# Kernel tuning notes

Hardware: AMD Instinct MI355X
Metric: run time of the kernel (lower is better)

## Reference

```python
import math
import jax, jax.numpy as jnp
from jax import lax
import numpy as np

D_MODEL = 1024
BATCH = 2
SEQ = 8192
DEPTH = 4

N_META = 16
BLK = 128
PAD_LEAD = BLK - N_META
D_MIX = 2 * D_MODEL
N_MIXERS = 4
D_GROUP = D_MIX // N_MIXERS
HEAD_DIM = 64
N_HG = D_GROUP // HEAD_DIM

FOX_HEADS = N_HG
MLA_HEADS = N_HG
MLA_NOPE = HEAD_DIM
MLA_ROPE = 32
MLA_V = HEAD_DIM
MLA_Q_RANK = D_MODEL // 4
MLA_KV_RANK = D_MODEL // 8
DSA_HEADS = N_HG
DSA_KV = 2
IDX_HEADS = 8
IDX_DIM = 64
TOPK_MAX = 256
SWA_HEADS = N_HG
SWA_KV = 2
WINDOW = 128
REL_BUCKETS = 32
REL_MAX_DIST = 128
ROPE_BASE = 10000.0
LN_EPS = 1e-5
RMS_EPS = 1e-6
NEG = -1e30
ALPHA = (2 * DEPTH) ** 0.25
BETA = (8 * DEPTH) ** -0.25

IN_COLS = (
    ('a_q', FOX_HEADS * HEAD_DIM), ('a_k', FOX_HEADS * HEAD_DIM), ('a_v', FOX_HEADS * HEAD_DIM),
    ('a_f', FOX_HEADS), ('a_g', D_GROUP),
    ('b_cq', MLA_Q_RANK), ('b_ckv', MLA_KV_RANK), ('b_kr', MLA_ROPE), ('b_g', D_GROUP),
    ('c_q', DSA_HEADS * HEAD_DIM), ('c_k', DSA_KV * HEAD_DIM), ('c_v', DSA_KV * HEAD_DIM),
    ('c_iq', IDX_HEADS * IDX_DIM), ('c_ik', IDX_DIM), ('c_iw', IDX_HEADS), ('c_g', D_GROUP),
    ('d_q', SWA_HEADS * HEAD_DIM), ('d_k', SWA_KV * HEAD_DIM), ('d_v', SWA_KV * HEAD_DIM), ('d_g', D_GROUP),
)
VALUE_COLS = ('a_v', 'c_v', 'd_v')
D_IN = sum(s for _, s in IN_COLS)


def split_cols(h):
    out = {}
    off = 0
    for name, size in IN_COLS:
        out[name] = h[..., off:off + size]
        off += size
    return out


def layer_norm(x, g, b):
    xf = x.astype(jnp.float32)
    mu = jnp.mean(xf, axis=-1, keepdims=True)
    var = jnp.mean(jnp.square(xf - mu), axis=-1, keepdims=True)
    y = (xf - mu) * lax.rsqrt(var + LN_EPS) * g.astype(jnp.float32) + b.astype(jnp.float32)
    return y.astype(x.dtype)


def rms_norm(x, g):
    xf = x.astype(jnp.float32)
    y = xf * lax.rsqrt(jnp.mean(jnp.square(xf), axis=-1, keepdims=True) + RMS_EPS) * g.astype(jnp.float32)
    return y.astype(x.dtype)


def rope(x, pos):
    half = x.shape[-1] // 2
    freqs = ROPE_BASE ** (-jnp.arange(half, dtype=jnp.float32) / half)
    ang = pos.astype(jnp.float32)[:, None] * freqs[None, :]
    cos = jnp.cos(ang)[:, None, :]
    sin = jnp.sin(ang)[:, None, :]
    x1 = x[..., :half].astype(jnp.float32)
    x2 = x[..., half:].astype(jnp.float32)
    return jnp.concatenate([x1 * cos - x2 * sin, x1 * sin + x2 * cos], axis=-1).astype(x.dtype)


def t5_bucket(dist):
    n = jnp.maximum(dist, 0)
    max_exact = REL_BUCKETS // 2
    nf = jnp.maximum(n, 1).astype(jnp.float32)
    large = max_exact + (jnp.log(nf / max_exact) / math.log(REL_MAX_DIST / max_exact)
                         * (REL_BUCKETS - max_exact)).astype(jnp.int32)
    large = jnp.minimum(large, REL_BUCKETS - 1)
    return jnp.where(n < max_exact, n, large)


def causal_dense_attention(q, k, v, key_valid, scale, decay=None):
    B, P, H, _ = q.shape
    dv = v.shape[-1]
    nb = P // BLK
    kpos = jnp.arange(P)

    def one_block(i):
        start = i * BLK
        qb = lax.dynamic_slice_in_dim(q, start, BLK, axis=1)
        tpos = start + jnp.arange(BLK)
        logits = jnp.einsum('bqhd,bkhd->bhqk', qb, k, preferred_element_type=jnp.float32) * scale
        if decay is not None:
            cq = lax.dynamic_slice_in_dim(decay, start, BLK, axis=2)
            logits = logits + cq[..., None] - decay[:, :, None, :]
        mask = (kpos[None, :] <= tpos[:, None]) & key_valid[None, :]
        probs = jax.nn.softmax(jnp.where(mask, logits, NEG), axis=-1)
        return jnp.einsum('bhqk,bkhd->bqhd', probs.astype(v.dtype), v)

    out = lax.map(one_block, jnp.arange(nb))
    return jnp.transpose(out, (1, 0, 2, 3, 4)).reshape(B, P, H * dv)


def mla_attention(c_q, c_kv, k_rope, g_q, g_kv, w_uq, w_ukv, pos, key_valid):
    B, P, _ = c_q.shape
    q = (rms_norm(c_q, g_q) @ w_uq).reshape(B, P, MLA_HEADS, MLA_NOPE + MLA_ROPE)
    q = jnp.concatenate([q[..., :MLA_NOPE], rope(q[..., MLA_NOPE:], pos)], axis=-1)
    kv = (rms_norm(c_kv, g_kv) @ w_ukv).reshape(B, P, MLA_HEADS, MLA_NOPE + MLA_V)
    k_pe = jnp.broadcast_to(rope(k_rope[:, :, None, :], pos), (B, P, MLA_HEADS, MLA_ROPE))
    k = jnp.concatenate([kv[..., :MLA_NOPE], k_pe], axis=-1)
    v = kv[..., MLA_NOPE:]
    return causal_dense_attention(q, k, v, key_valid, (MLA_NOPE + MLA_ROPE) ** -0.5)


def dsa_sparse_attention(q, k, v, iq, ik, iw, key_valid, rel_bias_c, top_k):
    B, P, G, R, d = q.shape
    nb = P // BLK
    kpos = jnp.arange(P)
    gather = jax.vmap(lambda arr, idx: arr[idx])

    def one_block(i):
        start = i * BLK
        tpos = start + jnp.arange(BLK)
        qb = lax.dynamic_slice_in_dim(q, start, BLK, axis=1)
        iqb = lax.dynamic_slice_in_dim(iq, start, BLK, axis=1)
        iwb = lax.dynamic_slice_in_dim(iw, start, BLK, axis=1)
        s = jnp.einsum('bqhd,bkd->bqhk', iqb, ik, preferred_element_type=jnp.float32) * IDX_DIM ** -0.5
        score = jnp.einsum('bqhk,bqh->bqk', jax.nn.relu(s), iwb.astype(jnp.float32)) * IDX_HEADS ** -0.5
        adm = (kpos[None, :] <= tpos[:, None]) & key_valid[None, :]
        score = jnp.where(adm[None], score, NEG)
        _, idx = lax.top_k(score, top_k)
        k_sel = gather(k, idx)
        v_sel = gather(v, idx)
        logits = jnp.einsum('bqgrd,bqkgd->bgrqk', qb, k_sel, preferred_element_type=jnp.float32) * d ** -0.5
        bias = rel_bias_c[t5_bucket(tpos[None, :, None] - idx)].astype(jnp.float32)
        bias = bias.reshape(B, BLK, top_k, G, R).transpose(0, 3, 4, 1, 2)
        sel_ok = (idx <= tpos[None, :, None]) & key_valid[idx]
        logits = jnp.where(sel_ok[:, None, None], logits + bias, NEG)
        probs = jax.nn.softmax(logits, axis=-1)
        return jnp.einsum('bgrqk,bqkgd->bqgrd', probs.astype(v.dtype), v_sel)

    out = lax.map(one_block, jnp.arange(nb))
    return jnp.transpose(out, (1, 0, 2, 3, 4, 5)).reshape(B, P, G * R * d)


def sliding_window_sink_attention(q, k, v, key_valid, rel_bias_d, sinks):
    B, P, G, R, d = q.shape
    nb = P // BLK
    qb = q.reshape(B, nb, BLK, G, R, d)
    kb = k.reshape(B, nb, BLK, G, d)
    vb = v.reshape(B, nb, BLK, G, d)
    zero = jnp.zeros_like(kb[:, :1])
    kk = jnp.concatenate([jnp.concatenate([zero, kb[:, :-1]], axis=1), kb], axis=2)
    vv = jnp.concatenate([jnp.concatenate([zero, vb[:, :-1]], axis=1), vb], axis=2)
    qi = jnp.arange(BLK)
    kj = jnp.arange(2 * BLK)
    dist = BLK + qi[:, None] - kj[None, :]
    kabs = (jnp.arange(nb)[:, None] - 1) * BLK + kj[None, :]
    kval = (kabs >= 0) & key_valid[jnp.clip(kabs, 0, P - 1)]
    mask = ((dist >= 0) & (dist < WINDOW))[None] & kval[:, None, :]
    bias = rel_bias_d[t5_bucket(dist)].astype(jnp.float32)
    bias = bias.reshape(BLK, 2 * BLK, G, R).transpose(2, 3, 0, 1)
    logits = jnp.einsum('bnqgrd,bnkgd->bngrqk', qb, kk, preferred_element_type=jnp.float32) * d ** -0.5 + bias
    logits = jnp.where(mask[None, :, None, None], logits, NEG)
    sink = sinks.astype(jnp.float32).reshape(G, R)[None, None, :, :, None, None]
    m = jnp.maximum(jnp.max(logits, axis=-1, keepdims=True), sink)
    e = jnp.exp(logits - m)
    probs = e / (jnp.sum(e, axis=-1, keepdims=True) + jnp.exp(sink - m))
    out = jnp.einsum('bngrqk,bnkgd->bnqgrd', probs.astype(v.dtype), vv)
    return out.reshape(B, P, G * R * d)


def hybrid_layer(x, pos, key_valid, rel_bias, top_k, w_in, b_f, g_q, g_kv, w_uq, w_ukv, sinks, w_out, ln_g, ln_b):
    B, P, _ = x.shape
    h = split_cols(x @ w_in)
    qa = h['a_q'].reshape(B, P, FOX_HEADS, HEAD_DIM)
    ka = h['a_k'].reshape(B, P, FOX_HEADS, HEAD_DIM)
    va = h['a_v'].reshape(B, P, FOX_HEADS, HEAD_DIM)
    logf = jax.nn.log_sigmoid(h['a_f'].astype(jnp.float32) + b_f.astype(jnp.float32))
    decay = jnp.transpose(jnp.cumsum(logf, axis=1), (0, 2, 1))
    out_a = causal_dense_attention(qa, ka, va, key_valid, HEAD_DIM ** -0.5, decay)
    out_b = mla_attention(h['b_cq'], h['b_ckv'], h['b_kr'], g_q, g_kv, w_uq, w_ukv, pos, key_valid)
    rc = DSA_HEADS // DSA_KV
    out_c = dsa_sparse_attention(
        h['c_q'].reshape(B, P, DSA_KV, rc, HEAD_DIM),
        h['c_k'].reshape(B, P, DSA_KV, HEAD_DIM),
        h['c_v'].reshape(B, P, DSA_KV, HEAD_DIM),
        h['c_iq'].reshape(B, P, IDX_HEADS, IDX_DIM), h['c_ik'], h['c_iw'],
        key_valid, rel_bias[:, :DSA_HEADS], top_k)
    rd = SWA_HEADS // SWA_KV
    out_d = sliding_window_sink_attention(
        h['d_q'].reshape(B, P, SWA_KV, rd, HEAD_DIM),
        h['d_k'].reshape(B, P, SWA_KV, HEAD_DIM),
        h['d_v'].reshape(B, P, SWA_KV, HEAD_DIM),
        key_valid, rel_bias[:, DSA_HEADS:], sinks)
    mixed = jnp.concatenate([
        out_a * jax.nn.silu(h['a_g']), out_b * jax.nn.silu(h['b_g']),
        out_c * jax.nn.silu(h['c_g']), out_d * jax.nn.silu(h['d_g'])], axis=-1)
    y = mixed @ w_out
    return layer_norm(ALPHA * x + y, ln_g, ln_b)


def setup_inputs(seed: int = 0) -> dict:
    key = jax.random.key(seed)
    ks = jax.random.split(key, 16)
    f32 = jnp.float32
    col_scale = jnp.asarray(np.concatenate(
        [np.full((s,), BETA if name in VALUE_COLS else 1.0, dtype=np.float32) for name, s in IN_COLS]))
    ukv_scale = jnp.concatenate([jnp.ones((MLA_HEADS, MLA_NOPE), f32),
                                 jnp.full((MLA_HEADS, MLA_V), BETA, f32)], axis=-1).reshape(-1)
    return {
        'x': jax.random.normal(ks[0], (BATCH, SEQ, D_MODEL), f32),
        'meta_tokens': jax.random.normal(ks[1], (N_META, D_MODEL), f32),
        'ln0_g': 1.0 + 0.02 * jax.random.normal(ks[2], (D_MODEL,), f32),
        'ln0_b': 0.02 * jax.random.normal(ks[3], (D_MODEL,), f32),
        'rel_bias': 0.5 * jax.random.normal(ks[4], (REL_BUCKETS, DSA_HEADS + SWA_HEADS), f32),
        'w_in': jax.random.normal(ks[5], (DEPTH, D_MODEL, D_IN), f32) * D_MODEL ** -0.5 * col_scale,
        'b_f': 1.0 + 0.1 * jax.random.normal(ks[6], (DEPTH, FOX_HEADS), f32),
        'mla_gq': 1.0 + 0.02 * jax.random.normal(ks[7], (DEPTH, MLA_Q_RANK), f32),
        'mla_gkv': 1.0 + 0.02 * jax.random.normal(ks[8], (DEPTH, MLA_KV_RANK), f32),
        'w_uq': jax.random.normal(ks[9], (DEPTH, MLA_Q_RANK, MLA_HEADS * (MLA_NOPE + MLA_ROPE)), f32) * MLA_Q_RANK ** -0.5,
        'w_ukv': jax.random.normal(ks[10], (DEPTH, MLA_KV_RANK, MLA_HEADS * (MLA_NOPE + MLA_V)), f32) * MLA_KV_RANK ** -0.5 * ukv_scale,
        'sinks': 0.5 * jax.random.normal(ks[11], (DEPTH, SWA_HEADS), f32),
        'w_out': jax.random.normal(ks[12], (DEPTH, D_MIX, D_MODEL), f32) * D_MIX ** -0.5 * BETA,
        'ln_g': 1.0 + 0.02 * jax.random.normal(ks[13], (DEPTH, D_MODEL), f32),
        'ln_b': 0.02 * jax.random.normal(ks[14], (DEPTH, D_MODEL), f32),
    }


def reference(x, meta_tokens, ln0_g, ln0_b, rel_bias, w_in, b_f, mla_gq, mla_gkv, w_uq, w_ukv, sinks, w_out, ln_g, ln_b):
    B, S, D = x.shape
# ... rest of the reference not shown
```

## Files before the change

kernel.hip:

```cpp
#include <hip/hip_runtime.h>
#include <hip/hip_cooperative_groups.h>
#include <cstdio>
namespace cg = cooperative_groups;

#define DI __device__ __forceinline__
typedef __attribute__((ext_vector_type(8))) short bf16x8;
typedef __attribute__((ext_vector_type(16))) float f32x16;
typedef __attribute__((ext_vector_type(4))) float f32x4;
typedef __attribute__((ext_vector_type(2))) float f32x2;
typedef __attribute__((ext_vector_type(2))) __bf16 bf2_t;
typedef __attribute__((ext_vector_type(4))) unsigned u32x4;
typedef __attribute__((ext_vector_type(2))) unsigned u32x2;
typedef unsigned short u16;
#define MFMA32(a, b, c) __builtin_amdgcn_mfma_f32_32x32x16_bf16((a), (b), (c), 0, 0, 0)

constexpr int NB = 2, PP = 8448, PV = 8320, LEAD = 112, DM = 1024, MT = NB * PP, SEQ = 8192;
constexpr int LDH = 5376, NIN = 6144;
constexpr int HQ_A = 0, HK_A = 512, HG_A = 1024, HCQ_B = 1536, HCKV_B = 1792, HG_B = 1920, HQ_C = 2432, HK_C = 2944, HV_C = 3072,
              HIQ_C = 3200, HG_C = 3712, HQ_D = 4224, HK_D = 4736, HG_D = 4864;
constexpr int D_IN = 6128;
constexpr float LOG2E = 1.4426950408889634f;
constexpr float NEGL = -1e30f;
constexpr float ALPHA = 1.681792830507429f;
constexpr int LDS_JOB = 135168;
constexpr int LDS_BYTES = LDS_JOB + 64;
constexpr int GEMM_STAGE = 55296;
constexpr int NTHREADS = 512;
#define REP_P1 1
#define REP_P2 1
#define REP_P3 1
#define SC_FOX 1.0f
#define SC_MLA 1.0f
#define SC_SWA 1.0f
#define SC_DSA 1.0f

struct Params {
  const float *x, *meta, *ln0_g, *ln0_b, *rel_bias, *w_in, *b_f, *gq, *gkv, *w_uq, *w_ukv, *sinks, *w_out, *ln_g, *ln_b;
  float* out;
  u16 *Wt_in, *Wt_out, *Wt_uq, *Wt_ukv;
  u16 *H, *Xb, *Mix, *VtA, *VtD, *VtB, *Qm, *Km, *Kpe, *IK, *IDX;
  float *R, *LOGF, *CUM, *IW, *ROPE;
  unsigned* ctr;
  unsigned* bar;
};

DI unsigned pk2(float a, float b) { f32x2 v = {a, b}; return __builtin_bit_cast(unsigned, __builtin_convertvector(v, bf2_t)); }
DI float bf_lo(unsigned u) { return __uint_as_float(u << 16); }
DI float bf_hi(unsigned u) { return __uint_as_float(u & 0xffff0000u); }
DI int opaque_tid() { int t = threadIdx.x; asm volatile("" : "+v"(t)); return t; }
DI int crow(int i, int h) { return (i & 3) + 8 * (i >> 2) + 4 * h; }
DI float wsum(float v) { for (int o = 32; o > 0; o >>= 1) v += __shfl_xor(v, o); return v; }
DI float wmax(float v) { for (int o = 32; o > 0; o >>= 1) v = fmaxf(v, __shfl_xor(v, o)); return v; }
DI int wsumi(int v) { for (int o = 32; o > 0; o >>= 1) v += __shfl_xor(v, o); return v; }
DI float silu(float g) { return g / (1.f + __expf(-g)); }
DI float dot2(unsigned a, unsigned b, float c) { return __builtin_amdgcn_fdot2_f32_bf16(__builtin_bit_cast(bf2_t, a), __builtin_bit_cast(bf2_t, b), c, false); }
template <int CTRL> DI float dpp_add(float v) { return v + __int_as_float(__builtin_amdgcn_mov_dpp(__float_as_int(v), CTRL, 0xF, 0xF, true)); }
DI int t5_bucket(int n) {
  if (n < 16) return n;
  int lg = 16 + (int)(logf((float)n / 16.f) / logf(8.f) * 16.f);
  return lg < 31 ? lg : 31;
}

DI int next_job(unsigned* ctr, char* lds, int& pending, int njobs) {
  int* sj = (int*)(lds + LDS_JOB);
  __syncthreads();
  if (threadIdx.x == 0) *sj = pending;
  __syncthreads();
  const int j = *sj;
  if (threadIdx.x == 0 && j < njobs) pending = (int)atomicAdd(ctr, 1u);
  return j;
}

template <bool SWAP, class Epi>
DI void gemm_tile(const u16* __restrict__ A, int lda, const u16* __restrict__ Bw, int ldb, int K, char* lds, Epi epi) {
  const int tid = opaque_tid(), lane = tid & 63, w = tid >> 6, r = lane & 31, h = lane >> 5;
  const int wm = w & 3, wn = w >> 2;
  f32x16 acc[2][2];
#pragma unroll
  for (int a = 0; a < 2; ++a)
#pragma unroll
    for (int b = 0; b < 2; ++b)
#pragma unroll
      for (int i = 0; i < 16; ++i) acc[a][b][i] = 0.f;
  const int lrow = tid >> 3, lkc = tid & 7;
  u32x4 ra0[4], rb0[2], ra1[4], rb1[2];
  const u16* ap = A + (size_t)lrow * lda + lkc * 8;
  const u16* bp = Bw + (size_t)lrow * ldb + lkc * 8;
  const int nk = K >> 6;
  auto gload = [&](int kt, u32x4* ra, u32x4* rb) {
#pragma unroll
    for (int j = 0; j < 4; ++j) ra[j] = *(const u32x4*)(ap + (size_t)(64 * j) * lda + kt * 64);
#pragma unroll
    for (int j = 0; j < 2; ++j) rb[j] = *(const u32x4*)(bp + (size_t)(64 * j) * ldb + kt * 64);
  };
  auto lstore = [&](int st, const u32x4* ra, const u32x4* rb) {
    char* base = lds + st * GEMM_STAGE;
#pragma unroll
    for (int j = 0; j < 4; ++j) *(u32x4*)(base + ((lrow + 64 * j) * 72 + lkc * 8) * 2) = ra[j];
#pragma unroll
    for (int j = 0; j < 2; ++j) *(u32x4*)(base + 36864 + ((lrow + 64 * j) * 72 + lkc * 8) * 2) = rb[j];
  };
  auto compute = [&](int st) {
    const char* as = lds + st * GEMM_STAGE;
    const char* bs = as + 36864;
#pragma unroll
    for (int ks = 0; ks < 4; ++ks) {
      bf16x8 af[2], bfr[2];
#pragma unroll
      for (int mi = 0; mi < 2; ++mi) af[mi] = *(const bf16x8*)(as + ((wm * 64 + mi * 32 + r) * 72 + ks * 16 + 8 * h) * 2);
#pragma unroll
      for (int ni = 0; ni < 2; ++ni) bfr[ni] = *(const bf16x8*)(bs + ((wn * 64 + ni * 32 + r) * 72 + ks * 16 + 8 * h) * 2);
#pragma unroll
      for (int mi = 0; mi < 2; ++mi)
#pragma unroll
        for (int ni = 0; ni < 2; ++ni) {
          if (SWAP) acc[mi][ni] = MFMA32(bfr[ni], af[mi], acc[mi][ni]);
          else acc[mi][ni] = MFMA32(af[mi], bfr[ni], acc[mi][ni]);
        }
    }
  };
  gload(0, ra0, rb0);
  lstore(0, ra0, rb0);
  gload(1, ra1, rb1);
  __syncthreads();
  for (int kt = 0; kt < nk; kt += 2) {
    if (kt + 2 < nk) gload(kt + 2, ra0, rb0);
    compute(0);
    lstore(1, ra1, rb1);
    __syncthreads();
    if (kt + 3 < nk) gload(kt + 3, ra1, rb1);
    compute(1);
    if (kt + 2 < nk) lstore(0, ra0, rb0);
    __syncthreads();
  }
#pragma unroll
// ... 561 lines not shown
          }
        }
      }
      tmax = fmaxf(tmax, __shfl_xor(tmax, 32));
      const float mn = fmaxf(m, tmax);
      const float alpha = __builtin_amdgcn_exp2f(m - mn);
      const bool resc = __any(m != mn);
      m = mn;
      f32x2 ps2 = {0.f, 0.f};
      const f32x2 mnv = {mn, mn};
      const f32x2 scx = rawpath ? sc2v : (f32x2){1.f, 1.f};
#pragma unroll
      for (int kr = 0; kr < 2; ++kr)
#pragma unroll
        for (int i = 0; i < 16; i += 2) {
          f32x2 v2 = {s[kr][i], s[kr][i + 1]};
          v2 = v2 * scx - mnv;
          f32x2 p2 = {__builtin_amdgcn_exp2f(v2[0]), __builtin_amdgcn_exp2f(v2[1])};
          s[kr][i] = p2[0]; s[kr][i + 1] = p2[1];
          ps2 += p2;
        }
      const float ps = ps2[0] + ps2[1];
      lsum = lsum * alpha + ps;
      if (resc)
#pragma unroll
      for (int d = 0; d < 2; ++d)
#pragma unroll
        for (int i = 0; i < 16; ++i) o[d][i] *= alpha;
#pragma unroll
      for (int kr = 0; kr < 2; ++kr) {
#pragma unroll
        for (int s2 = 0; s2 < 2; ++s2) {
          u32x4 pp = {pk2(s[kr][8 * s2], s[kr][8 * s2 + 1]), pk2(s[kr][8 * s2 + 2], s[kr][8 * s2 + 3]),
                      pk2(s[kr][8 * s2 + 4], s[kr][8 * s2 + 5]), pk2(s[kr][8 * s2 + 6], s[kr][8 * s2 + 7])};
          bf16x8 pf = __builtin_bit_cast(bf16x8, pp);
#pragma unroll
          for (int d = 0; d < 2; ++d) o[d] = MFMA32(__builtin_bit_cast(bf16x8, vfr[kr][s2][d]), pf, o[d]);
        }
      }
    }
    if (more) lstore(st ^ 1);
    if (MODE == 0) {
      if (more) {
        const float enext = (cnext - cref) * LOG2E;
        const bool okl = (qn * kmx * sc2 - enext) <= (m - 40.f);
        const bool okw = __all(okl);
        if (lane == 0) stopf[(kt & 1) * 8 + w] = okw ? 1 : 0;
      }
    }
    __syncthreads();
    if (MODE == 0) {
      if (more) {
        const int* sf = stopf + (kt & 1) * 8;
        if (sf[0] & sf[1] & sf[2] & sf[3] & sf[4] & sf[5] & sf[6] & sf[7]) break;
      }
    }
  }
  lsum += __shfl_xor(lsum, 32);
  float f;
  if (MODE == 2) {
    const float s2 = p.sinks[l * 8 + head] * LOG2E;
    const float mf = fmaxf(m, s2);
    const float em = __builtin_amdgcn_exp2f(m - mf);
    f = em / (lsum * em + __builtin_amdgcn_exp2f(s2 - mf));
  } else {
    f = lsum > 0.f ? 1.f / lsum : 0.f;
  }
  f *= (MODE == 0 ? SC_FOX : (MODE == 1 ? SC_MLA : SC_SWA));
  u16* mp = p.Mix + tokq * 2048 + (MODE == 0 ? 0 : (MODE == 1 ? 512 : 1536)) + head * 64;
#pragma unroll
  for (int d = 0; d < 2; ++d)
#pragma unroll
    for (int g = 0; g < 4; ++g) {
      const int dd = d * 32 + 8 * g + 4 * h;
      u32x2 gv = *(const u32x2*)(gptr + dd);
      float g0 = silu(bf_lo(gv[0])), g1 = silu(bf_hi(gv[0])), g2 = silu(bf_lo(gv[1])), g3 = silu(bf_hi(gv[1]));
      u32x2 ov = {pk2(o[d][4 * g] * f * g0, o[d][4 * g + 1] * f * g1), pk2(o[d][4 * g + 2] * f * g2, o[d][4 * g + 3] * f * g3)};
      *(u32x2*)(mp + dd) = ov;
    }
}

DI void dsa_job(const Params& p, int b, int tq0, char* lds) {
  const int tid = opaque_tid(), lane = tid & 63, w = tid >> 6;
  float* biasC = (float*)(lds + 81920);
  int* btab = (int*)(lds + 81920 + 1024);
  if (tid < 256) biasC[tid] = p.rel_bias[(tid >> 3) * 16 + (tid & 7)];
  if (tid < 128) btab[tid] = t5_bucket(tid);
  __syncthreads();
  char* wl = lds + w * 10240;
  float* Pl = (float*)wl;
  int* kid = (int*)(wl + 8192);
  const int tq = tq0 + w;
  const size_t tok = (size_t)b * PP + tq;
  const u16* Hb = p.H + (size_t)b * PP * LDH;
  int kk[4], ku[4];
  {
    u32x2 iv = *(const u32x2*)(p.IDX + tok * 256 + 4 * lane);
    kk[0] = iv[0] & 0xffff; kk[1] = iv[0] >> 16; kk[2] = iv[1] & 0xffff; kk[3] = iv[1] >> 16;
#pragma unroll
    for (int j = 0; j < 4; ++j) ku[j] = (kk[j] == 0xFFFF) ? LEAD : kk[j];
    u32x4 kv4 = {(unsigned)ku[0], (unsigned)ku[1], (unsigned)ku[2], (unsigned)ku[3]};
    ((u32x4*)kid)[lane] = kv4;
  }
  __builtin_amdgcn_wave_barrier();
  const int ksub = lane >> 4, g = (lane >> 3) & 1, dc = lane & 7;
  {
    u32x4 qr[4];
#pragma unroll
    for (int hh = 0; hh < 4; ++hh) qr[hh] = *(const u32x4*)(p.H + tok * LDH + HQ_C + (g * 4 + hh) * 64 + dc * 8);
    const u16* kb = Hb + HK_C + g * 64 + dc * 8;
    u32x4 kA[8], kB[8];
#pragma unroll
    for (int s = 0; s < 8; ++s) kA[s] = *(const u32x4*)(kb + (size_t)kid[4 * s + ksub] * LDH);
#pragma unroll 1
    for (int gp = 0; gp < 4; ++gp) {
#pragma unroll
      for (int s = 0; s < 8; ++s) kB[s] = *(const u32x4*)(kb + (size_t)kid[4 * ((2 * gp + 1) * 8 + s) + ksub] * LDH);
#pragma unroll
      for (int s = 0; s < 8; ++s) {
        const int slot = 4 * (2 * gp * 8 + s) + ksub;
        const u32x4 kv = kA[s];
        f32x4 a;
#pragma unroll
        for (int hh = 0; hh < 4; ++hh) {
          float t = dot2(kv[0], qr[hh][0], 0.f); t = dot2(kv[1], qr[hh][1], t); t = dot2(kv[2], qr[hh][2], t); t = dot2(kv[3], qr[hh][3], t);
          t = dpp_add<0xB1>(t); t = dpp_add<0x4E>(t); t = dpp_add<0x141>(t);
          a[hh] = t;
        }
        if (dc == 0) *(f32x4*)(Pl + slot * 8 + g * 4) = a;
      }
      if (gp < 3) {
#pragma unroll
        for (int s = 0; s < 8; ++s) kA[s] = *(const u32x4*)(kb + (size_t)kid[4 * ((2 * gp + 2) * 8 + s) + ksub] * LDH);
      }
#pragma unroll
      for (int s = 0; s < 8; ++s) {
        const int slot = 4 * ((2 * gp + 1) * 8 + s) + ksub;
        const u32x4 kv = kB[s];
        f32x4 a;
#pragma unroll
        for (int hh = 0; hh < 4; ++hh) {
          float t = dot2(kv[0], qr[hh][0], 0.f); t = dot2(kv[1], qr[hh][1], t); t = dot2(kv[2], qr[hh][2], t); t = dot2(kv[3], qr[hh][3], t);
          t = dpp_add<0xB1>(t); t = dpp_add<0x4E>(t); t = dpp_add<0x141>(t);
          a[hh] = t;
        }
        if (dc == 0) *(f32x4*)(Pl + slot * 8 + g * 4) = a;
      }
    }
  }
  __builtin_amdgcn_wave_barrier();
  float lg[4][8];
#pragma unroll
  for (int j = 0; j < 4; ++j) {
    const f32x4 v0 = *(const f32x4*)(Pl + (4 * lane + j) * 8), v1 = *(const f32x4*)(Pl + (4 * lane + j) * 8 + 4);
#pragma unroll
    for (int e = 0; e < 4; ++e) { lg[j][e] = v0[e]; lg[j][4 + e] = v1[e]; }
  }
  int bk[4];
#pragma unroll
  for (int j = 0; j < 4; ++j) { int dist = tq - ku[j]; bk[j] = (dist < 128) ? btab[dist & 127] : 31; }
#pragma unroll
  for (int hd = 0; hd < 8; ++hd) {
    float mx = NEGL;
#pragma unroll
    for (int j = 0; j < 4; ++j) {
      float v = lg[j][hd] * 0.125f + biasC[bk[j] * 8 + hd];
      v = (kk[j] == 0xFFFF) ? NEGL : v;
      lg[j][hd] = v;
      mx = fmaxf(mx, v);
    }
    mx = wmax(mx);
    float sm = 0.f;
#pragma unroll
    for (int j = 0; j < 4; ++j) { float e = __expf(lg[j][hd] - mx); lg[j][hd] = e; sm += e; }
    sm = wsum(sm);
    const float inv = 1.f / sm;
#pragma unroll
    for (int j = 0; j < 4; ++j) lg[j][hd] *= inv;
  }
#pragma unroll
  for (int j = 0; j < 4; ++j) {
    f32x4 v0 = {lg[j][0], lg[j][1], lg[j][2], lg[j][3]}, v1 = {lg[j][4], lg[j][5], lg[j][6], lg[j][7]};
    *(f32x4*)(Pl + (4 * lane + j) * 8) = v0;
    *(f32x4*)(Pl + (4 * lane + j) * 8 + 4) = v1;
  }
  __builtin_amdgcn_wave_barrier();
  const u16* vb = Hb + HV_C + g * 64 + dc * 8;
  f32x2 acc2[4][4];
#pragma unroll
  for (int hh = 0; hh < 4; ++hh)
#pragma unroll
    for (int e = 0; e < 4; ++e) { acc2[hh][e][0] = 0.f; acc2[hh][e][1] = 0.f; }
  u32x4 vA[8], vB[8];
#pragma unroll
  for (int s = 0; s < 8; ++s) vA[s] = *(const u32x4*)(vb + (size_t)kid[4 * s + ksub] * LDH);
#pragma unroll 1
  for (int gp = 0; gp < 4; ++gp) {
#pragma unroll
    for (int s = 0; s < 8; ++s) vB[s] = *(const u32x4*)(vb + (size_t)kid[4 * ((2 * gp + 1) * 8 + s) + ksub] * LDH);
#pragma unroll
    for (int s = 0; s < 8; ++s) {
      const int slot = 4 * (2 * gp * 8 + s) + ksub;
      const f32x4 pp = *(const f32x4*)(Pl + slot * 8 + g * 4);
      const u32x4 vv = vA[s];
#pragma unroll
      for (int hh = 0; hh < 4; ++hh) {
        const f32x2 ph = {pp[hh], pp[hh]};
#pragma unroll
        for (int e = 0; e < 4; ++e) {
          const f32x2 vf2 = {bf_lo(vv[e]), bf_hi(vv[e])};
          acc2[hh][e] += ph * vf2;
        }
      }
    }
    if (gp < 3) {
#pragma unroll
      for (int s = 0; s < 8; ++s) vA[s] = *(const u32x4*)(vb + (size_t)kid[4 * ((2 * gp + 2) * 8 + s) + ksub] * LDH);
    }
#pragma unroll
    for (int s = 0; s < 8; ++s) {
      const int slot = 4 * ((2 * gp + 1) * 8 + s) + ksub;
      const f32x4 pp = *(const f32x4*)(Pl + slot * 8 + g * 4);
      const u32x4 vv = vB[s];
#pragma unroll
      for (int hh = 0; hh < 4; ++hh) {
        const f32x2 ph = {pp[hh], pp[hh]};
#pragma unroll
        for (int e = 0; e < 4; ++e) {
          const f32x2 vf2 = {bf_lo(vv[e]), bf_hi(vv[e])};
          acc2[hh][e] += ph * vf2;
        }
      }
    }
  }
  float acc[4][8];
#pragma unroll
  for (int hh = 0; hh < 4; ++hh)
#pragma unroll
    for (int e = 0; e < 8; ++e) { float v = acc2[hh][e >> 1][e & 1]; v += __shfl_xor(v, 16); v += __shfl_xor(v, 32); acc[hh][e] = v; }
  if (ksub == 0) {
#pragma unroll
    for (int hh = 0; hh < 4; ++hh) {
      const int hd = g * 4 + hh;
      u32x4 gv = *(const u32x4*)(p.H + tok * LDH + HG_C + hd * 64 + dc * 8);
      u32x4 ov;
#pragma unroll
      for (int e = 0; e < 4; ++e) ov[e] = pk2(acc[hh][2 * e] * SC_DSA * silu(bf_lo(gv[e])), acc[hh][2 * e + 1] * SC_DSA * silu(bf_hi(gv[e])));
      *(u32x4*)(p.Mix + tok * 2048 + 1024 + hd * 64 + dc * 8) = ov;
    }
  }
}

DI void outproj_tile(const Params& p, int mt, int nt, char* lds) {
  const int tid = opaque_tid(), lane = tid & 63, w = tid >> 6, r = lane & 31, h = lane >> 5;
  const int wm = w & 3, wn = w >> 2;
  const int m0 = mt * 256;
  gemm_tile<true>(p.Mix + (size_t)m0 * 2048, 2048, p.Wt_out + (size_t)nt * 128 * 2048, 2048, 2048, lds, [&](int mi, int ni, const f32x16& a) {
    const int tok = m0 + wm * 64 + mi * 32 + r;
    float* rp = p.R + (size_t)tok * DM + nt * 128 + wn * 64 + ni * 32;
#pragma unroll
    for (int g = 0; g < 4; ++g) {
      f32x4 v = *(const f32x4*)(rp + 8 * g + 4 * h);
#pragma unroll
      for (int e = 0; e < 4; ++e) v[e] = ALPHA * v[e] + a[4 * g + e];
      *(f32x4*)(rp + 8 * g + 4 * h) = v;
    }
  });
}

DI void ln_rows(const Params& p, int l) {
  const int tid = opaque_tid(), lane = tid & 63, w = tid >> 6;
  const float* gg = l < 0 ? p.ln0_g : p.ln_g + l * DM;
  const float* bb = l < 0 ? p.ln0_b : p.ln_b + l * DM;
  for (int row = blockIdx.x * 8 + w; row < MT; row += gridDim.x * 8) {
    const int b = row / PP, t = row - b * PP;
    f32x4 v[4];
    if (l < 0) {
      const float* src = nullptr;
      if (t >= 128 && t < PV) src = p.x + ((size_t)b * SEQ + (t - 128)) * DM;
      else if (t >= LEAD && t < 128) src = p.meta + (size_t)(t - LEAD) * DM;
#pragma unroll
      for (int j = 0; j < 4; ++j) {
        if (src) v[j] = *(const f32x4*)(src + lane * 4 + 256 * j);
        else { v[j][0] = 0.f; v[j][1] = 0.f; v[j][2] = 0.f; v[j][3] = 0.f; }
      }
    } else {
#pragma unroll
      for (int j = 0; j < 4; ++j) v[j] = *(const f32x4*)(p.R + (size_t)row * DM + lane * 4 + 256 * j);
    }
    float s = 0.f;
#pragma unroll
    for (int j = 0; j < 4; ++j) s += v[j][0] + v[j][1] + v[j][2] + v[j][3];
    const float mu = wsum(s) * (1.f / DM);
    float q = 0.f;
#pragma unroll
    for (int j = 0; j < 4; ++j)
#pragma unroll
      for (int e = 0; e < 4; ++e) { float d = v[j][e] - mu; q += d * d; }
    const float rstd = rsqrtf(wsum(q) * (1.f / DM) + 1e-5f);
#pragma unroll
    for (int j = 0; j < 4; ++j) {
      const int c = lane * 4 + 256 * j;
      f32x4 g4 = *(const f32x4*)(gg + c), b4 = *(const f32x4*)(bb + c);
      f32x4 y;
#pragma unroll
      for (int e = 0; e < 4; ++e) y[e] = (v[j][e] - mu) * rstd * g4[e] + b4[e];
      if (l == 3) {
        if (t >= 128 && t < PV) *(f32x4*)(p.out + ((size_t)b * SEQ + (t - 128)) * DM + c) = y;
      } else {
        *(f32x4*)(p.R + (size_t)row * DM + c) = y;
        u32x2 yb = {pk2(y[0], y[1]), pk2(y[2], y[3])};
        *(u32x2*)(p.Xb + (size_t)row * DM + c) = yb;
      }
    }
  }
}

DI int map_in(int n) {
  if (n < 512) return n;
  if (n < 1024) return n;
  if (n < 1536) return 1544 + (n - 1024);
  if (n < 1792) return 2056 + (n - 1536);
  if (n < 1920) return 2312 + (n - 1792);
  if (n < 2432) return 2472 + (n - 1920);
  if (n < 2944) return 2984 + (n - 2432);
  if (n < 3072) return 3496 + (n - 2944);
  if (n < 3200) return 3624 + (n - 3072);
  if (n < 3712) return 3752 + (n - 3200);
  if (n < 4224) return 4336 + (n - 3712);
  if (n < 4736) return 4848 + (n - 4224);
  if (n < 4864) return 5360 + (n - 4736);
  if (n < 5376) return 5616 + (n - 4864);
  if (n < 5408) return 2440 + (n - 5376);
  if (n < 5472) return 4264 + (n - 5408);
  if (n < 5480) return 1536 + (n - 5472);
  if (n < 5488) return 4328 + (n - 5480);
  if (n < 5504) return -1;
  if (n < 6016) return 1024 + (n - 5504);
  return 5488 + (n - 6016);
}
DI void conv_tile(const Params& p, int l, int tI, char* lds) {
  const int tid = opaque_tid();
  float* tile = (float*)lds;
  {
    const float* src; const float* ksc = nullptr; u16* dst; int ldsrc, K, kind, kt, ntile;
    if (tI < 1536) { kind = 0; kt = tI / 96; ntile = tI % 96; src = p.w_in + (size_t)l * DM * D_IN; ldsrc = D_IN; K = DM; dst = p.Wt_in; }
    else if (tI < 2048) { int u = tI - 1536; kind = 1; kt = u / 16; ntile = u % 16; src = p.w_out + (size_t)l * 2048 * DM; ldsrc = DM; K = 2048; dst = p.Wt_out; }
    else if (tI < 2096) { int u = tI - 2048; kind = 2; kt = u / 12; ntile = u % 12; src = p.w_uq + (size_t)l * 256 * 768; ldsrc = 768; K = 256; dst = p.Wt_uq; ksc = p.gq + l * 256; }
    else { int u = tI - 2096; kind = 3; kt = u / 16; ntile = u % 16; src = p.w_ukv + (size_t)l * 128 * 1024; ldsrc = 1024; K = 128; dst = p.Wt_ukv; ksc = p.gkv + l * 128; }
    const int k0 = kt * 64, n0 = ntile * 64;
    {
      const int nn = tid & 63;
      const int n = n0 + nn;
      int sc;
      if (kind == 0) sc = map_in(n);
      else if (kind == 3) sc = (n < 512) ? ((n >> 6) * 128 + (n & 63)) : (((n - 512) >> 6) * 128 + 64 + (n & 63));
      else sc = n;
#pragma unroll
      for (int j = 0; j < 8; ++j) {
        const int kk = (tid >> 6) + 8 * j;
        float v = 0.f;
        if (sc >= 0) v = src[(size_t)(k0 + kk) * ldsrc + sc];
        if (ksc) v *= ksc[k0 + kk];
        tile[nn * 65 + kk] = v;
      }
    }
    __syncthreads();
    {
      const int nn = tid >> 3, kc = (tid & 7) * 8;
      const float* tp = tile + nn * 65 + kc;
      u32x4 ov = {pk2(tp[0], tp[1]), pk2(tp[2], tp[3]), pk2(tp[4], tp[5]), pk2(tp[6], tp[7])};
      *(u32x4*)(dst + (size_t)(n0 + nn) * K + k0 + kc) = ov;
    }
    __syncthreads();
  }
}
DI void conv_weights(const Params& p, int l, char* lds, int lo, int hi) {
  for (int tI = lo + blockIdx.x; tI < hi; tI += gridDim.x) conv_tile(p, l, tI, lds);
}
DI void rope_table(const Params& p) {
  const int gt = blockIdx.x * NTHREADS + threadIdx.x;
  for (int i = gt; i < PP * 16; i += gridDim.x * NTHREADS) {
    const int t = i >> 4, c = i & 15;
    const float freq = powf(10000.f, -(float)c / 16.f);
    const float ang = (float)(t - LEAD) * freq;
    float sn, cs;
    sincosf(ang, &sn, &cs);
    p.ROPE[(size_t)t * 32 + c] = cs;
    p.ROPE[(size_t)t * 32 + 16 + c] = sn;
  }
}


#define XB_TMO      128
#define XB_XCNT(j)  (256  + 64 * (j))
#define XB_XSUB(j)  (1280 + 64 * (j))
#define XB_XGEN(j)  (2304 + 64 * (j))
#define XB_TOP      3328
#define XB_TOPGEN   3392
#define XCD_BAR_WORDS 3456
#define XB_SPIN_CAP (1u << 18)
DI unsigned xb_ld(unsigned* p) { return __hip_atomic_load(p, __ATOMIC_RELAXED, __HIP_MEMORY_SCOPE_AGENT); }
DI unsigned xb_add(unsigned* p, unsigned v) { return __hip_atomic_fetch_add(p, v, __ATOMIC_RELAXED, __HIP_MEMORY_SCOPE_AGENT); }
DI unsigned xb_xcc_id() { return (unsigned)__builtin_amdgcn_s_getreg((3 << 11) | 20) & 0xFu; }
#define XB_SPIN(cond, bar) do { unsigned _sp = 0; while (cond) { __builtin_amdgcn_s_sleep(1); \
    if ((++_sp & 255u) == 0u) { if (xb_ld(&(bar)[XB_TMO])) break; if (_sp > XB_SPIN_CAP) { atomicAdd(&(bar)[XB_TMO], 1u); break; } } } } while (0)
struct XcdBarrier { unsigned* bar; unsigned x; volatile unsigned* st; };
DI XcdBarrier xcd_barrier_post(unsigned* bar, volatile unsigned* st) {
  XcdBarrier b; b.bar = bar; b.x = xb_xcc_id(); b.st = st;
  if (threadIdx.x == 0) (void)xb_add(&bar[XB_XCNT(b.x)], 1u);
  return b;
}
DI void xcd_barrier_complete(unsigned* bar, unsigned x, unsigned& nloc, unsigned& nx) {
  const unsigned G = gridDim.x * gridDim.y * gridDim.z;
  unsigned sum, cnt, mine, sp = 0u;
  for (;;) {
    sum = 0u; cnt = 0u; mine = 0u;
#pragma unroll
    for (unsigned j = 0; j < 16; ++j) { const unsigned c = xb_ld(&bar[XB_XCNT(j)]); sum += c; cnt += (c > 0u) ? 1u : 0u; mine = (j == x) ? c : mine; }
    if (sum == G) break;
    __builtin_amdgcn_s_sleep(1);
    if ((++sp & 255u) == 0u) { if (xb_ld(&bar[XB_TMO])) break; if (sp > XB_SPIN_CAP) { atomicAdd(&bar[XB_TMO], 1u); break; } }
  }
  nloc = mine > 0u ? mine : 1u; nx = cnt > 0u ? cnt : 1u;
}
DI void xcd_barrier(const XcdBarrier& b) {
  asm volatile("s_waitcnt vmcnt(0)" ::: "memory");
  __syncthreads();
  if (threadIdx.x == 0) {
    unsigned* bar = b.bar;
    __builtin_amdgcn_s_waitcnt(0);
    unsigned nloc = b.st[0], nx = b.st[1];
    if (nloc == 0u) { xcd_barrier_complete(bar, b.x, nloc, nx); b.st[0] = nloc; b.st[1] = nx; }
    const unsigned old = xb_add(&bar[XB_XSUB(b.x)], 1u);
    const unsigned gen = old / nloc;
    if (old + 1u == (gen + 1u) * nloc) {
      __builtin_amdgcn_fence(__ATOMIC_RELEASE, "agent");
      asm volatile("s_waitcnt vmcnt(0)" ::: "memory");
      const unsigned og = xb_add(&bar[XB_TOP], 1u);
      const unsigned tg = og / nx;
      if (og + 1u == (tg + 1u) * nx) xb_add(&bar[XB_TOPGEN], 1u);
      else XB_SPIN(xb_ld(&bar[XB_TOPGEN]) == tg, bar);
      __builtin_amdgcn_fence(__ATOMIC_ACQUIRE, "agent");
      xb_add(&bar[XB_XGEN(b.x)], 1u);
      asm volatile("s_waitcnt vmcnt(0)" ::: "memory");
    } else {
      XB_SPIN(xb_ld(&bar[XB_XGEN(b.x)]) == gen, bar);
      __builtin_amdgcn_fence(__ATOMIC_ACQUIRE, "agent");
      asm volatile("s_waitcnt vmcnt(0)" ::: "memory");
    }
  }
  __syncthreads();
}

__global__ void __launch_bounds__(NTHREADS) mega(Params p) {
  extern __shared__ __attribute__((aligned(16))) char lds[];
  cg::grid_group grid = cg::this_grid();
  ln_rows(p, -1);
  conv_weights(p, 0, lds, 0, 2128);
  rope_table(p);
  if (blockIdx.x == 0) {
    if (threadIdx.x < 256) p.ctr[threadIdx.x] = 0u;
    for (int i = threadIdx.x; i < XCD_BAR_WORDS; i += NTHREADS) p.bar[i] = 0u;
  }
  volatile unsigned* xst = (volatile unsigned*)(lds + LDS_JOB + 16);
  if (threadIdx.x == 0) { xst[0] = 0u; xst[1] = 0u; }
  grid.sync();
  const XcdBarrier xb = xcd_barrier_post(p.bar, xst);
  for (int l = 0; l < 4; ++l) {
    for (int rep = 0; rep < REP_P1; ++rep) {
      for (int j = blockIdx.x; j < 66 * 48; j += gridDim.x) inproj_tile(p, l, j / 48, j % 48, lds);
      xcd_barrier(xb);
    }
    for (int rep = 0; rep < REP_P2; ++rep) {
      constexpr int NTK = 2 * 2052, NUP = 66 * 14, NJ = NTK + NUP + 16;
      int pending = 0;
      if (threadIdx.x == 0) pending = (int)atomicAdd(p.ctr + l * 2 + 8 * rep, 1u);
      for (;;) {
        const int j = next_job(p.ctr + l * 2 + 8 * rep, lds, pending, NJ);
        if (j >= NJ) break;
        if (j < 16) {
          cumsum_job(p, j, lds);
        } else if (j < 16 + NTK) {
          const int jj = j - 16;
          const int b = jj & 1, q = 2051 - (jj >> 1);
          topk_job(p, b, LEAD + 4 * q, lds);
        } else {
          const int u = j - 16 - NTK;
          upproj_tile(p, u / 14, u % 14, lds);
        }
      }
      xcd_barrier(xb);
    }
    for (int rep = 0; rep < REP_P3; ++rep) {
      constexpr int ND = 1056, NS = 528, NC = 2 * 1026, NJ = ND + NS + NC;
      int pending = 0;
      if (threadIdx.x == 0) pending = (int)atomicAdd(p.ctr + l * 2 + 1 + 8 * rep, 1u);
      for (;;) {
        const int j = next_job(p.ctr + l * 2 + 1 + 8 * rep, lds, pending, NJ);
        if (j >= NJ) break;
        if (j < ND) {
          const int qu = 32 - (j >> 5), rem = j & 31, kind = rem >> 4, b = (rem >> 3) & 1, head = rem & 7;
          if (kind == 0) attn_unit<64, 0>(p, l, b, head, qu, lds);
          else attn_unit<96, 1>(p, l, b, head, qu, lds);
        } else if (j < ND + NS) {
          const int u = j - ND;
          attn_unit<64, 2>(p, l, (u >> 3) & 1, u & 7, u >> 4, lds);
        } else {
          const int u = j - ND - NS;
          dsa_job(p, u & 1, LEAD + 8 * (u >> 1), lds);
        }
      }
      xcd_barrier(xb);
    }
    {
      const int NJ = 528 + (l < 3 ? 1616 : 0);
      int pending = 0;
      if (threadIdx.x == 0) pending = (int)atomicAdd(p.ctr + 16 + l, 1u);
      for (;;) {
        const int j = next_job(p.ctr + 16 + l, lds, pending, NJ);
        if (j >= NJ) break;
        if (j < 528) {
          outproj_tile(p, j >> 3, j & 7, lds);
        } else {
          const int f = j - 528;
          conv_tile(p, l + 1, f < 1536 ? f : f + 512, lds);
        }
      }
    }
    xcd_barrier(xb);
    ln_rows(p, l);
    if (l < 3) { conv_weights(p, l + 1, lds, 1536, 2048); xcd_barrier(xb); }
  }
}

extern "C" void kernel_launch(void* const* d_in, const int* in_sizes, int n_in, void* d_out, int out_size, void* d_ws, size_t ws_size,
                              hipStream_t stream) {
  static int grid = 0;
  if (grid == 0) {
    int dev = 0, cus = 0, per_cu = 0;
    hipGetDevice(&dev);
    hipDeviceGetAttribute(&cus, hipDeviceAttributeMultiprocessorCount, dev);
    if (hipFuncSetAttribute((const void*)mega, hipFuncAttributeMaxDynamicSharedMemorySize, LDS_BYTES) != hipSuccess) { fprintf(stderr, "hipFuncSetAttribute failed\n"); grid = -1; return; }
    hipOccupancyMaxActiveBlocksPerMultiprocessor(&per_cu, (const void*)mega, NTHREADS, LDS_BYTES);
    if (per_cu < 1) { fprintf(stderr, "occupancy query: %d\n", per_cu); grid = -1; return; }
    grid = cus * per_cu;
  }
  if (grid < 0) return;
  size_t off = 0;
  auto take = [&](size_t bytes) { size_t o = off; off += (bytes + 255) & ~(size_t)255; return (char*)d_ws + o; };
  Params p{};
  p.x = (const float*)d_in[0]; p.meta = (const float*)d_in[1]; p.ln0_g = (const float*)d_in[2]; p.ln0_b = (const float*)d_in[3];
  p.rel_bias = (const float*)d_in[4]; p.w_in = (const float*)d_in[5]; p.b_f = (const float*)d_in[6]; p.gq = (const float*)d_in[7];
  p.gkv = (const float*)d_in[8]; p.w_uq = (const float*)d_in[9]; p.w_ukv = (const float*)d_in[10]; p.sinks = (const float*)d_in[11];
  p.w_out = (const float*)d_in[12]; p.ln_g = (const float*)d_in[13]; p.ln_b = (const float*)d_in[14];
  p.out = (float*)d_out;
  p.ctr = (unsigned*)take(1024);
  p.bar = (unsigned*)take(XCD_BAR_WORDS * 4);
  p.Wt_in = (u16*)take((size_t)NIN * DM * 2);
  p.Wt_out = (u16*)take((size_t)DM * 2048 * 2);
  p.Wt_uq = (u16*)take((size_t)768 * 256 * 2);
  p.Wt_ukv = (u16*)take((size_t)1024 * 128 * 2);
  p.H = (u16*)take((size_t)MT * LDH * 2);
  p.Mix = (u16*)take((size_t)MT * 2048 * 2);
  p.Xb = p.Mix;
  p.VtA = (u16*)take((size_t)NB * 512 * PP * 2);
  p.VtD = (u16*)take((size_t)NB * 128 * PP * 2);
  p.R = (float*)take((size_t)MT * DM * 4);
  p.IDX = (u16*)take((size_t)MT * 256 * 2);
  p.IK = (u16*)take((size_t)MT * 64 * 2);
  p.Kpe = (u16*)take((size_t)MT * 32 * 2);
  p.IW = (float*)take((size_t)MT * 8 * 4);
  p.LOGF = (float*)take((size_t)NB * 8 * PP * 4);
  p.CUM = (float*)take((size_t)NB * 8 * PP * 4);
  p.ROPE = (float*)take((size_t)PP * 32 * 4);
  if (off > ws_size) { fprintf(stderr, "workspace too small: need %zu have %zu\n", off, ws_size); return; }
  {
    char* ob = (char*)d_out;
    p.Qm = (u16*)ob; ob += (size_t)MT * 768 * 2;
    p.Km = (u16*)ob; ob += (size_t)MT * 512 * 2;
    p.VtB = (u16*)ob; ob += (size_t)NB * 512 * PP * 2;
    if ((size_t)(ob - (char*)d_out) > (size_t)out_size * 4) { fprintf(stderr, "d_out too small for scratch\n"); return; }
  }
  hipMemsetAsync(p.ctr, 0, 1024 + XCD_BAR_WORDS * 4, stream);
  void* args[] = {&p};
  hipError_t e = hipLaunchCooperativeKernel((const void*)mega, dim3(grid), dim3(NTHREADS), args, LDS_BYTES, stream);
  if (e != hipSuccess) fprintf(stderr, "cooperative launch failed: %s (grid %d)\n", hipGetErrorString(e), grid);
}
```

Baseline: 6.929 ms.

## Use MFMA for DSA scores, faster wave reductions, restructure out-proj and weight conversion

```diff
diff --git a/kernel.hip b/kernel.hip
--- a/kernel.hip
+++ b/kernel.hip
@@ -22,7 +22,7 @@
 constexpr float LOG2E = 1.4426950408889634f;
 constexpr float NEGL = -1e30f;
 constexpr float ALPHA = 1.681792830507429f;
-constexpr int LDS_JOB = 135168;
+constexpr int LDS_JOB = 147456;
 constexpr int LDS_BYTES = LDS_JOB + 64;
 constexpr int GEMM_STAGE = 55296;
 constexpr int NTHREADS = 512;
@@ -49,8 +49,21 @@
 DI float bf_hi(unsigned u) { return __uint_as_float(u & 0xffff0000u); }
 DI int opaque_tid() { int t = threadIdx.x; asm volatile("" : "+v"(t)); return t; }
 DI int crow(int i, int h) { return (i & 3) + 8 * (i >> 2) + 4 * h; }
-DI float wsum(float v) { for (int o = 32; o > 0; o >>= 1) v += __shfl_xor(v, o); return v; }
-DI float wmax(float v) { for (int o = 32; o > 0; o >>= 1) v = fmaxf(v, __shfl_xor(v, o)); return v; }
+template <int CTRL> DI float dpp_mov(float v) { return __int_as_float(__builtin_amdgcn_mov_dpp(__float_as_int(v), CTRL, 0xF, 0xF, true)); }
+DI float wsum(float v) {
+  v += dpp_mov<0xB1>(v); v += dpp_mov<0x4E>(v); v += dpp_mov<0x141>(v); v += dpp_mov<0x140>(v);
+  u32x2 r = __builtin_amdgcn_permlane16_swap(__float_as_uint(v), __float_as_uint(v), false, false);
+  v = __uint_as_float(r[0]) + __uint_as_float(r[1]);
+  r = __builtin_amdgcn_permlane32_swap(__float_as_uint(v), __float_as_uint(v), false, false);
+  return __uint_as_float(r[0]) + __uint_as_float(r[1]);
+}
+DI float wmax(float v) {
+  v = fmaxf(v, dpp_mov<0xB1>(v)); v = fmaxf(v, dpp_mov<0x4E>(v)); v = fmaxf(v, dpp_mov<0x141>(v)); v = fmaxf(v, dpp_mov<0x140>(v));
+  u32x2 r = __builtin_amdgcn_permlane16_swap(__float_as_uint(v), __float_as_uint(v), false, false);
+  v = fmaxf(__uint_as_float(r[0]), __uint_as_float(r[1]));
+  r = __builtin_amdgcn_permlane32_swap(__float_as_uint(v), __float_as_uint(v), false, false);
+  return fmaxf(__uint_as_float(r[0]), __uint_as_float(r[1]));
+}
 DI int wsumi(int v) { for (int o = 32; o > 0; o >>= 1) v += __shfl_xor(v, o); return v; }
 DI float silu(float g) { return g / (1.f + __expf(-g)); }
 DI float dot2(unsigned a, unsigned b, float c) { return __builtin_amdgcn_fdot2_f32_bf16(__builtin_bit_cast(bf2_t, a), __builtin_bit_cast(bf2_t, b), c, false); }
@@ -778,12 +791,9 @@
 
 DI void dsa_job(const Params& p, int b, int tq0, char* lds) {
   const int tid = opaque_tid(), lane = tid & 63, w = tid >> 6;
-  float* biasC = (float*)(lds + 81920);
-  int* btab = (int*)(lds + 81920 + 1024);
-  if (tid < 256) biasC[tid] = p.rel_bias[(tid >> 3) * 16 + (tid & 7)];
-  if (tid < 128) btab[tid] = t5_bucket(tid);
-  __syncthreads();
-  char* wl = lds + w * 10240;
+  float* biasC = (float*)(lds + 143360);
+  int* btab = (int*)(lds + 143360 + 1024);
+  char* wl = lds + w * 17920;
   float* Pl = (float*)wl;
   int* kid = (int*)(wl + 8192);
   const int tq = tq0 + w;
@@ -798,51 +808,50 @@
     u32x4 kv4 = {(unsigned)ku[0], (unsigned)ku[1], (unsigned)ku[2], (unsigned)ku[3]};
     ((u32x4*)kid)[lane] = kv4;
   }
+  u32x4 gvp[4];
+#pragma unroll
+  for (int hh = 0; hh < 4; ++hh) gvp[hh] = *(const u32x4*)(p.H + tok * LDH + HG_C + (((lane >> 3) & 1) * 4 + hh) * 64 + (lane & 7) * 8);
   __builtin_amdgcn_wave_barrier();
   const int ksub = lane >> 4, g = (lane >> 3) & 1, dc = lane & 7;
   {
-    u32x4 qr[4];
-#pragma unroll
-    for (int hh = 0; hh < 4; ++hh) qr[hh] = *(const u32x4*)(p.H + tok * LDH + HQ_C + (g * 4 + hh) * 64 + dc * 8);
-    const u16* kb = Hb + HK_C + g * 64 + dc * 8;
-    u32x4 kA[8], kB[8];
-#pragma unroll
-    for (int s = 0; s < 8; ++s) kA[s] = *(const u32x4*)(kb + (size_t)kid[4 * s + ksub] * LDH);
+    const int r = lane & 31, h = lane >> 5, pc = lane & 15;
+    char* kst = wl + 9216;
+    bf16x8 qb[8];
+#pragma unroll
+    for (int ks = 0; ks < 8; ++ks) {
+      u32x4 v = {0u, 0u, 0u, 0u};
+      if (r < 8 && (ks >> 2) == (r >> 2)) v = *(const u32x4*)(p.H + tok * LDH + HQ_C + r * 64 + (ks & 3) * 16 + 8 * h);
+      qb[ks] = __builtin_bit_cast(bf16x8, v);
+    }
+    const u16* kbase = Hb + HK_C + pc * 8;
+    u32x4 st0[8], st1[8];
+#pragma unroll
+    for (int s2 = 0; s2 < 8; ++s2) st0[s2] = *(const u32x4*)(kbase + (size_t)kid[4 * s2 + ksub] * LDH);
+#pragma unroll
+    for (int s2 = 0; s2 < 8; ++s2) st1[s2] = *(const u32x4*)(kbase + (size_t)kid[32 + 4 * s2 + ksub] * LDH);
+    auto chunk = [&](int c, u32x4* stc) {
+#pragma unroll
+      for (int s2 = 0; s2 < 8; ++s2) *(u32x4*)(kst + (4 * s2 + ksub) * 272 + pc * 16) = stc[s2];
+      if (c + 2 < 8) {
+#pragma unroll
+        for (int s2 = 0; s2 < 8; ++s2) stc[s2] = *(const u32x4*)(kbase + (size_t)kid[32 * (c + 2) + 4 * s2 + ksub] * LDH);
+      }
+      bf16x8 af[8];
+#pragma unroll
+      for (int ks = 0; ks < 8; ++ks) af[ks] = *(const bf16x8*)(kst + r * 272 + ks * 32 + 16 * h);
+      __builtin_amdgcn_sched_barrier(0);
+      f32x16 acc0, acc1;
+#pragma unroll
+      for (int i = 0; i < 16; ++i) { acc0[i] = 0.f; acc1[i] = 0.f; }
+#pragma unroll
+      for (int ks = 0; ks < 8; ks += 2) { acc0 = MFMA32(af[ks], qb[ks], acc0); acc1 = MFMA32(af[ks + 1], qb[ks + 1], acc1); }
+      if (r < 8) {
+#pragma unroll
+        for (int i = 0; i < 16; ++i) Pl[(32 * c + crow(i, h)) * 8 + r] = acc0[i] + acc1[i];
+      }
+    };
 #pragma unroll 1
-    for (int gp = 0; gp < 4; ++gp) {
-#pragma unroll
-      for (int s = 0; s < 8; ++s) kB[s] = *(const u32x4*)(kb + (size_t)kid[4 * ((2 * gp + 1) * 8 + s) + ksub] * LDH);
-#pragma unroll
-      for (int s = 0; s < 8; ++s) {
-        const int slot = 4 * (2 * gp * 8 + s) + ksub;
-        const u32x4 kv = kA[s];
-        f32x4 a;
-#pragma unroll
-        for (int hh = 0; hh < 4; ++hh) {
-          float t = dot2(kv[0], qr[hh][0], 0.f); t = dot2(kv[1], qr[hh][1], t); t = dot2(kv[2], qr[hh][2], t); t = dot2(kv[3], qr[hh][3], t);
-          t = dpp_add<0xB1>(t); t = dpp_add<0x4E>(t); t = dpp_add<0x141>(t);
-          a[hh] = t;
-        }
-        if (dc == 0) *(f32x4*)(Pl + slot * 8 + g * 4) = a;
-      }
-      if (gp < 3) {
-#pragma unroll
-        for (int s = 0; s < 8; ++s) kA[s] = *(const u32x4*)(kb + (size_t)kid[4 * ((2 * gp + 2) * 8 + s) + ksub] * LDH);
-      }
-#pragma unroll
-      for (int s = 0; s < 8; ++s) {
-        const int slot = 4 * ((2 * gp + 1) * 8 + s) + ksub;
-        const u32x4 kv = kB[s];
-        f32x4 a;
-#pragma unroll
-        for (int hh = 0; hh < 4; ++hh) {
-          float t = dot2(kv[0], qr[hh][0], 0.f); t = dot2(kv[1], qr[hh][1], t); t = dot2(kv[2], qr[hh][2], t); t = dot2(kv[3], qr[hh][3], t);
-          t = dpp_add<0xB1>(t); t = dpp_add<0x4E>(t); t = dpp_add<0x141>(t);
-          a[hh] = t;
-        }
-        if (dc == 0) *(f32x4*)(Pl + slot * 8 + g * 4) = a;
-      }
-    }
+    for (int c = 0; c < 8; c += 2) { chunk(c, st0); chunk(c + 1, st1); }
   }
   __builtin_amdgcn_wave_barrier();
   float lg[4][8];
@@ -887,18 +896,17 @@
   for (int hh = 0; hh < 4; ++hh)
 #pragma unroll
     for (int e = 0; e < 4; ++e) { acc2[hh][e][0] = 0.f; acc2[hh][e][1] = 0.f; }
-  u32x4 vA[8], vB[8];
-#pragma unroll
-  for (int s = 0; s < 8; ++s) vA[s] = *(const u32x4*)(vb + (size_t)kid[4 * s + ksub] * LDH);
-#pragma unroll 1
-  for (int gp = 0; gp < 4; ++gp) {
-#pragma unroll
-    for (int s = 0; s < 8; ++s) vB[s] = *(const u32x4*)(vb + (size_t)kid[4 * ((2 * gp + 1) * 8 + s) + ksub] * LDH);
-#pragma unroll
-    for (int s = 0; s < 8; ++s) {
-      const int slot = 4 * (2 * gp * 8 + s) + ksub;
+  u32x4 vA[16], vB[16];
+  auto pv_load = [&](int grp, u32x4* dst) {
+#pragma unroll
+    for (int s = 0; s < 16; ++s) dst[s] = *(const u32x4*)(vb + (size_t)kid[4 * (grp * 16 + s) + ksub] * LDH);
+  };
+  auto pv_fma = [&](int grp, const u32x4* src) {
+#pragma unroll
+    for (int s = 0; s < 16; ++s) {
+      const int slot = 4 * (grp * 16 + s) + ksub;
       const f32x4 pp = *(const f32x4*)(Pl + slot * 8 + g * 4);
-      const u32x4 vv = vA[s];
+      const u32x4 vv = src[s];
 #pragma unroll
       for (int hh = 0; hh < 4; ++hh) {
         const f32x2 ph = {pp[hh], pp[hh]};
@@ -909,26 +917,15 @@
         }
       }
     }
-    if (gp < 3) {
-#pragma unroll
-      for (int s = 0; s < 8; ++s) vA[s] = *(const u32x4*)(vb + (size_t)kid[4 * ((2 * gp + 2) * 8 + s) + ksub] * LDH);
-    }
-#pragma unroll
-    for (int s = 0; s < 8; ++s) {
-      const int slot = 4 * ((2 * gp + 1) * 8 + s) + ksub;
-      const f32x4 pp = *(const f32x4*)(Pl + slot * 8 + g * 4);
-      const u32x4 vv = vB[s];
-#pragma unroll
-      for (int hh = 0; hh < 4; ++hh) {
-        const f32x2 ph = {pp[hh], pp[hh]};
-#pragma unroll
-        for (int e = 0; e < 4; ++e) {
-          const f32x2 vf2 = {bf_lo(vv[e]), bf_hi(vv[e])};
-          acc2[hh][e] += ph * vf2;
-        }
-      }
-    }
-  }
+  };
+  pv_load(0, vA);
+  pv_load(1, vB);
+  pv_fma(0, vA);
+  pv_load(2, vA);
+  pv_fma(1, vB);
+  pv_load(3, vB);
+  pv_fma(2, vA);
+  pv_fma(3, vB);
   float acc[4][8];
 #pragma unroll
   for (int hh = 0; hh < 4; ++hh)
@@ -938,7 +935,7 @@
 #pragma unroll
     for (int hh = 0; hh < 4; ++hh) {
       const int hd = g * 4 + hh;
-      u32x4 gv = *(const u32x4*)(p.H + tok * LDH + HG_C + hd * 64 + dc * 8);
+      const u32x4 gv = gvp[hh];
       u32x4 ov;
 #pragma unroll
       for (int e = 0; e < 4; ++e) ov[e] = pk2(acc[hh][2 * e] * SC_DSA * silu(bf_lo(gv[e])), acc[hh][2 * e + 1] * SC_DSA * silu(bf_hi(gv[e])));
@@ -1035,10 +1032,10 @@
   if (n < 6016) return 1024 + (n - 5504);
   return 5488 + (n - 6016);
 }
-DI void conv_tile(const Params& p, int l, int tI, char* lds) {
+DI void conv_weights(const Params& p, int l, char* lds) {
   const int tid = opaque_tid();
   float* tile = (float*)lds;
-  {
+  for (int tI = blockIdx.x; tI < 2128; tI += gridDim.x) {
     const float* src; const float* ksc = nullptr; u16* dst; int ldsrc, K, kind, kt, ntile;
     if (tI < 1536) { kind = 0; kt = tI / 96; ntile = tI % 96; src = p.w_in + (size_t)l * DM * D_IN; ldsrc = D_IN; K = DM; dst = p.Wt_in; }
     else if (tI < 2048) { int u = tI - 1536; kind = 1; kt = u / 16; ntile = u % 16; src = p.w_out + (size_t)l * 2048 * DM; ldsrc = DM; K = 2048; dst = p.Wt_out; }
@@ -1070,9 +1067,6 @@
     }
     __syncthreads();
   }
-}
-DI void conv_weights(const Params& p, int l, char* lds, int lo, int hi) {
-  for (int tI = lo + blockIdx.x; tI < hi; tI += gridDim.x) conv_tile(p, l, tI, lds);
 }
 DI void rope_table(const Params& p) {
   const int gt = blockIdx.x * NTHREADS + threadIdx.x;
@@ -1153,7 +1147,7 @@
   extern __shared__ __attribute__((aligned(16))) char lds[];
   cg::grid_group grid = cg::this_grid();
   ln_rows(p, -1);
-  conv_weights(p, 0, lds, 0, 2128);
+  conv_weights(p, 0, lds);
   rope_table(p);
   if (blockIdx.x == 0) {
     if (threadIdx.x < 256) p.ctr[threadIdx.x] = 0u;
@@ -1190,6 +1184,12 @@
     }
     for (int rep = 0; rep < REP_P3; ++rep) {
       constexpr int ND = 1056, NS = 528, NC = 2 * 1026, NJ = ND + NS + NC;
+      {
+        float* biasC = (float*)(lds + 143360);
+        int* btab = (int*)(lds + 143360 + 1024);
+        if (threadIdx.x < 256) biasC[threadIdx.x] = p.rel_bias[(threadIdx.x >> 3) * 16 + (threadIdx.x & 7)];
+        if (threadIdx.x < 128) btab[threadIdx.x] = t5_bucket(threadIdx.x);
+      }
       int pending = 0;
       if (threadIdx.x == 0) pending = (int)atomicAdd(p.ctr + l * 2 + 1 + 8 * rep, 1u);
       for (;;) {
@@ -1209,24 +1209,13 @@
       }
       xcd_barrier(xb);
     }
-    {
-      const int NJ = 528 + (l < 3 ? 1616 : 0);
-      int pending = 0;
-      if (threadIdx.x == 0) pending = (int)atomicAdd(p.ctr + 16 + l, 1u);
-      for (;;) {
-        const int j = next_job(p.ctr + 16 + l, lds, pending, NJ);
-        if (j >= NJ) break;
-        if (j < 528) {
-          outproj_tile(p, j >> 3, j & 7, lds);
-        } else {
-          const int f = j - 528;
-          conv_tile(p, l + 1, f < 1536 ? f : f + 512, lds);
-        }
-      }
+    for (int j = blockIdx.x; j < 66 * 8; j += gridDim.x) {
+      const int x = j & 7, a = j >> 3;
+      outproj_tile(p, 2 * (a >> 1) + (x >> 2), 2 * (x & 3) + (a & 1), lds);
     }
     xcd_barrier(xb);
     ln_rows(p, l);
-    if (l < 3) { conv_weights(p, l + 1, lds, 1536, 2048); xcd_barrier(xb); }
+    if (l < 3) { conv_weights(p, l + 1, lds); xcd_barrier(xb); }
   }
 }
 
```

Measured after the change: 6.793 ms. 1.02x faster.
